# Performance work log

Measured on AMD Instinct MI355X. Metric: run time of the kernel, lower is better.

## Reference

```python
"""Two post-norm (DeepNorm) layers of a hybrid autoregressive decoder trunk.

Per layer:
  1. hybrid token-mixing sublayer: one combined input projection whose columns are
     partitioned into [gMLP u | gMLP v | attn q | attn k | attn v | gate A | gate B].
     Branch A: chunked causal spatial-gating MLP (gMLP SGU, chunks of 128, 8 channel groups).
     Branch B: sliding-window (128) grouped-query attention with rotary and per-head sinks,
     computed in banded 128-query blocks (current + previous key block).
     Each branch is projected to D_MODEL, merged by per-channel sigmoid gates, then one
     output projection.  x <- LN(alpha*x + mixer(x)).
  2. memory cross-attention (4 heads) into mem.  x <- LN(alpha*x + xattn(x, mem)).
  3. squared-ReLU MLP (4*D_MODEL).  x <- LN(alpha*x + mlp(x)).

Inputs: x (BATCH, SEQ, D_MODEL), mem (BATCH, 256, D_MODEL), per-layer parameters stacked on
a leading DEPTH axis.  Output: (BATCH, SEQ, D_MODEL).
"""
import jax, jax.numpy as jnp
from jax import lax

D_MODEL = 2048
BATCH = 4
SEQ = 4096
DEPTH = 2

MEM_LEN = 256
CHUNK = 128
GMLP_WIDTH = 1024
GMLP_GROUPS = 8
GMLP_GROUP_DIM = GMLP_WIDTH // GMLP_GROUPS
N_Q_HEADS = 16
N_KV_HEADS = 4
HEAD_DIM = 64
ATTN_WIDTH = N_Q_HEADS * HEAD_DIM
KV_WIDTH = N_KV_HEADS * HEAD_DIM
WINDOW = 128
ROPE_THETA = 10000.0
X_HEADS = 4
X_HEAD_DIM = 128
X_WIDTH = X_HEADS * X_HEAD_DIM
D_FF = 4 * D_MODEL
LN_EPS = 1e-5
ALPHA = (2 * DEPTH) ** 0.25
BETA = (8 * DEPTH) ** -0.25

OFF_U = GMLP_WIDTH
OFF_V = 2 * GMLP_WIDTH
OFF_Q = OFF_V + ATTN_WIDTH
OFF_K = OFF_Q + KV_WIDTH
OFF_VA = OFF_K + KV_WIDTH
OFF_GA = OFF_VA + D_MODEL
IN_WIDTH = OFF_GA + D_MODEL


def layer_norm(x, g, b):
    xf = x.astype(jnp.float32)
    mu = jnp.mean(xf, axis=-1, keepdims=True)
    var = jnp.mean(jnp.square(xf - mu), axis=-1, keepdims=True)
    y = (xf - mu) * lax.rsqrt(var + LN_EPS)
    return (y * g.astype(jnp.float32) + b.astype(jnp.float32)).astype(x.dtype)


def rope_tables(seq):
    inv = 1.0 / (ROPE_THETA ** (jnp.arange(0, HEAD_DIM, 2, dtype=jnp.float32) / HEAD_DIM))
    pos = jnp.arange(seq, dtype=jnp.float32)
    ang = pos[:, None] * inv[None, :]
    return jnp.cos(ang), jnp.sin(ang)


def apply_rope(x, cos, sin):
    xf = x.astype(jnp.float32)
    x1, x2 = jnp.split(xf, 2, axis=-1)
    c = cos[None, :, None, :]
    s = sin[None, :, None, :]
    return jnp.concatenate([x1 * c - x2 * s, x2 * c + x1 * s], axis=-1).astype(x.dtype)


def chunked_spatial_gating(u, v, ln_g, ln_b, w_s, b_s):
    bsz, seq, _ = u.shape
    n_chunks = seq // CHUNK
    v = layer_norm(v, ln_g, ln_b)
    vc = v.reshape(bsz, n_chunks, CHUNK, GMLP_GROUPS, GMLP_GROUP_DIM)
    causal = jnp.tril(jnp.ones((CHUNK, CHUNK), dtype=bool))
    w = jnp.where(causal[None], w_s, 0.0)
    mixed = jnp.einsum('gts,bnsgc->bntgc', w, vc) + b_s.T[None, None, :, :, None]
    return u * mixed.reshape(bsz, seq, GMLP_WIDTH)


def sliding_window_attention(q, k, v, sinks):
    bsz, seq, _, _ = q.shape
    n_blk = seq // WINDOW
    grp = N_Q_HEADS // N_KV_HEADS
    qb = q.reshape(bsz, n_blk, WINDOW, N_KV_HEADS, grp, HEAD_DIM)
    kb = k.reshape(bsz, n_blk, WINDOW, N_KV_HEADS, HEAD_DIM)
    vb = v.reshape(bsz, n_blk, WINDOW, N_KV_HEADS, HEAD_DIM)
    pad = ((0, 0), (1, 0), (0, 0), (0, 0), (0, 0))
    kk = jnp.concatenate([jnp.pad(kb, pad)[:, :-1], kb], axis=2)
    vv = jnp.concatenate([jnp.pad(vb, pad)[:, :-1], vb], axis=2)
    scores = jnp.einsum('bnqhgd,bnkhd->bnhgqk', qb, kk).astype(jnp.float32) * (HEAD_DIM ** -0.5)
    q_loc = jnp.arange(WINDOW)[:, None]
    k_loc = jnp.arange(2 * WINDOW)[None, :]
    band = (k_loc <= q_loc + WINDOW) & (k_loc > q_loc)
    blk = jnp.arange(n_blk)[:, None, None]
    valid = band[None] & (blk * WINDOW + k_loc[None] - WINDOW >= 0)
    scores = jnp.where(valid[None, :, None, None], scores, -jnp.inf)
    sink = sinks.astype(jnp.float32).reshape(N_KV_HEADS, grp)[None, None, :, :, None, None]
    m = jnp.maximum(jnp.max(scores, axis=-1, keepdims=True), sink)
    p = jnp.exp(scores - m)
    probs = (p / (jnp.sum(p, axis=-1, keepdims=True) + jnp.exp(sink - m))).astype(v.dtype)
    out = jnp.einsum('bnhgqk,bnkhd->bnqhgd', probs, vv)
    return out.reshape(bsz, seq, ATTN_WIDTH)


def hybrid_mixer(x, w_in, b_gate, ln_v_g, ln_v_b, w_s, b_s, sinks, w_br_a, w_br_b, w_o, cos, sin):
    bsz, seq, _ = x.shape
    proj = x @ w_in
    u, v, q, k, va, ga, gb = jnp.split(proj, [OFF_U, OFF_V, OFF_Q, OFF_K, OFF_VA, OFF_GA], axis=-1)
    ya = chunked_spatial_gating(jax.nn.gelu(u), jax.nn.gelu(v), ln_v_g, ln_v_b, w_s, b_s) @ w_br_a
    q = apply_rope(q.reshape(bsz, seq, N_Q_HEADS, HEAD_DIM), cos, sin)
    k = apply_rope(k.reshape(bsz, seq, N_KV_HEADS, HEAD_DIM), cos, sin)
    va = va.reshape(bsz, seq, N_KV_HEADS, HEAD_DIM)
    yb = sliding_window_attention(q, k, va, sinks) @ w_br_b
    merged = jax.nn.sigmoid(ga + b_gate[:D_MODEL]) * ya + jax.nn.sigmoid(gb + b_gate[D_MODEL:]) * yb
    return merged @ w_o


def memory_cross_attention(x, mem, w_xq, w_xkv, w_xo):
    bsz, seq, _ = x.shape
    q = (x @ w_xq).reshape(bsz, seq, X_HEADS, X_HEAD_DIM)
    k, v = jnp.split(mem @ w_xkv, 2, axis=-1)
    k = k.reshape(bsz, MEM_LEN, X_HEADS, X_HEAD_DIM)
    v = v.reshape(bsz, MEM_LEN, X_HEADS, X_HEAD_DIM)
    s = jnp.einsum('bqhd,bkhd->bhqk', q, k).astype(jnp.float32) * (X_HEAD_DIM ** -0.5)
    p = jax.nn.softmax(s, axis=-1).astype(v.dtype)
    o = jnp.einsum('bhqk,bkhd->bqhd', p, v).reshape(bsz, seq, X_WIDTH)
    return o @ w_xo


def squared_relu_mlp(x, w_up, w_down):
    return jnp.square(jax.nn.relu(x @ w_up)) @ w_down


def setup_inputs(seed: int = 0) -> dict:
    key = jax.random.key(seed)
    ks = jax.random.split(key, 26)
    f32 = jnp.float32
    L, D = DEPTH, D_MODEL

    def nrm(k, shape, scale):
        return jax.random.normal(k, shape, f32) * scale

    return {
        "x": nrm(ks[0], (BATCH, SEQ, D), 1.0),
        "mem": nrm(ks[1], (BATCH, MEM_LEN, D), 1.0),
        "w_in": nrm(ks[2], (L, D, IN_WIDTH), D ** -0.5),
        "b_gate": nrm(ks[3], (L, 2 * D), 0.1),
        "ln_v_g": 1.0 + nrm(ks[4], (L, GMLP_WIDTH), 0.02),
        "ln_v_b": nrm(ks[5], (L, GMLP_WIDTH), 0.02),
        "w_s": nrm(ks[6], (L, GMLP_GROUPS, CHUNK, CHUNK), 0.05),
        "b_s": 1.0 + nrm(ks[7], (L, GMLP_GROUPS, CHUNK), 0.1),
        "sinks": nrm(ks[8], (L, N_Q_HEADS), 0.5),
        "w_br_a": nrm(ks[9], (L, GMLP_WIDTH, D), GMLP_WIDTH ** -0.5),
        "w_br_b": nrm(ks[10], (L, ATTN_WIDTH, D), ATTN_WIDTH ** -0.5),
        "w_o": nrm(ks[11], (L, D, D), BETA * D ** -0.5),
        "ln1_g": 1.0 + nrm(ks[12], (L, D), 0.02),
        "ln1_b": nrm(ks[13], (L, D), 0.02),
        "w_xq": nrm(ks[14], (L, D, X_WIDTH), D ** -0.5),
        "w_xkv": nrm(ks[15], (L, D, 2 * X_WIDTH), D ** -0.5),
        "w_xo": nrm(ks[16], (L, X_WIDTH, D), BETA * X_WIDTH ** -0.5),
        "ln2_g": 1.0 + nrm(ks[17], (L, D), 0.02),
        "ln2_b": nrm(ks[18], (L, D), 0.02),
        "w_up": nrm(ks[19], (L, D, D_FF), D ** -0.5),
        "w_down": nrm(ks[20], (L, D_FF, D), BETA * D_FF ** -0.5),
        "ln3_g": 1.0 + nrm(ks[21], (L, D), 0.02),
        "ln3_b": nrm(ks[22], (L, D), 0.02),
    }


def reference(x, mem, w_in, b_gate, ln_v_g, ln_v_b, w_s, b_s, sinks, w_br_a, w_br_b, w_o,
              ln1_g, ln1_b, w_xq, w_xkv, w_xo, ln2_g, ln2_b, w_up, w_down, ln3_g, ln3_b):
    cos, sin = rope_tables(x.shape[1])
    for l in range(DEPTH):
        y = hybrid_mixer(x, w_in[l], b_gate[l], ln_v_g[l], ln_v_b[l], w_s[l], b_s[l], sinks[l],
                         w_br_a[l], w_br_b[l], w_o[l], cos, sin)
        x = layer_norm(ALPHA * x + y, ln1_g[l], ln1_b[l])
        y = memory_cross_attention(x, mem, w_xq[l], w_xkv[l], w_xo[l])
        x = layer_norm(ALPHA * x + y, ln2_g[l], ln2_b[l])
        y = squared_relu_mlp(x, w_up[l], w_down[l])
        x = layer_norm(ALPHA * x + y, ln3_g[l], ln3_b[l])
    return x
```

## Files before the change

kernel.hip:

```cpp
#include <hip/hip_runtime.h>
#include <hip/hip_cooperative_groups.h>
#include <cstdio>
namespace cg = cooperative_groups;

#ifndef LAUNCH_PER_PHASE
#define LAUNCH_PER_PHASE 0
#endif

#define LAS __attribute__((address_space(3)))
typedef unsigned short bf16_t;
typedef short bf16x8 __attribute__((ext_vector_type(8)));
typedef float f32x4 __attribute__((ext_vector_type(4)));
typedef unsigned u32x4 __attribute__((ext_vector_type(4)));
typedef unsigned u32x2 __attribute__((ext_vector_type(2)));

constexpr int M = 16384, D = 2048, SEQ = 4096, NIN = 7680, GW = 1024, AW = 1024, KVW = 256, XW = 512, FF = 8192, MROWS = 1024, DEPTH = 2;
constexpr float ALPHA = 1.4142135623730951f, LN_EPS = 1e-5f;
constexpr int LDS_BYTES = 144384;
constexpr int RS_OFF = 131072, CV_OFF = 135168;
constexpr int NPH = 10;
constexpr int XCD_BAR_WORDS_C = 3456;

constexpr size_t WS_WIN = 0;
constexpr size_t WS_WBRA = WS_WIN + (size_t)NIN * D * 2;
constexpr size_t WS_WBRB = WS_WBRA + (size_t)D * GW * 2;
constexpr size_t WS_WO = WS_WBRB + (size_t)D * AW * 2;
constexpr size_t WS_WXQ = WS_WO + (size_t)D * D * 2;
constexpr size_t WS_WXKV = WS_WXQ + (size_t)XW * D * 2;
constexpr size_t WS_WXO = WS_WXKV + (size_t)2 * XW * D * 2;
constexpr size_t WS_WUP = WS_WXO + (size_t)D * XW * 2;
constexpr size_t WS_WDN = WS_WUP + (size_t)FF * D * 2;
constexpr size_t WS_XB = WS_WDN + (size_t)D * FF * 2;
constexpr size_t WS_R1 = WS_XB + (size_t)M * D * 2;
constexpr size_t R1_GU = 0, R1_GV = R1_GU + (size_t)M * GW * 2, R1_Q = R1_GV + (size_t)M * GW * 2, R1_K = R1_Q + (size_t)M * AW * 2,
                 R1_V = R1_K + (size_t)M * KVW * 2, R1_SA = R1_V + (size_t)M * KVW * 2, R1_SB = R1_SA + (size_t)M * D * 2;
constexpr size_t WS_R2 = WS_R1 + (size_t)M * FF * 2;
constexpr size_t WS_MEMB = WS_R2 + (size_t)M * D * 2;
constexpr size_t WS_XKV = WS_MEMB + (size_t)MROWS * D * 2;
constexpr size_t WS_ROPE = WS_XKV + (size_t)MROWS * 2 * XW * 2;
constexpr size_t WS_BAR = WS_ROPE + (size_t)SEQ * 32 * 2 * 4;
constexpr size_t WS_STATS = WS_BAR + (size_t)XCD_BAR_WORDS_C * 4;
constexpr size_t WS_STATSV = WS_STATS + (size_t)2 * M * 32 * 2 * 4;
constexpr size_t WS_CS = WS_STATSV + (size_t)M * 16 * 2 * 4;
constexpr size_t CS_IN = 0, CS_XQ = CS_IN + (size_t)8 * NIN, CS_UP = CS_XQ + (size_t)8 * XW, CS_END_F = CS_UP + (size_t)8 * FF;
constexpr size_t WS_END = WS_CS + CS_END_F * 4;

struct Params {
    const float* in[23];
    float* out;
    unsigned char* ws;
    int ph_lo, ph_hi;
};

__device__ __forceinline__ unsigned cvt_pk_bf16(float lo, float hi) { unsigned r; asm volatile("v_cvt_pk_bf16_f32 %0, %1, %2" : "=v"(r) : "v"(lo), "v"(hi)); return r; }
__device__ __forceinline__ float bf_lo(unsigned w) { return __uint_as_float(w << 16); }
__device__ __forceinline__ float bf_hi(unsigned w) { return __uint_as_float(w & 0xffff0000u); }
__device__ __forceinline__ float bf2f(bf16_t b) { return __uint_as_float(((unsigned)b) << 16); }
__device__ __forceinline__ bf16_t f2bf(float f) { return (bf16_t)(cvt_pk_bf16(f, 0.f) & 0xffffu); }
__device__ __forceinline__ float gelu_tanh(float x) { const float u = x * (-2.302208198f - 0.1029432397f * x * x); return x * __builtin_amdgcn_rcpf(1.f + __builtin_amdgcn_exp2f(u)); }
__device__ __forceinline__ float sigmoidf_(float x) { return __builtin_amdgcn_rcpf(1.f + __builtin_amdgcn_exp2f(-1.4426950408889634f * x)); }
__device__ __forceinline__ float shflx(float v, int k, int lane) { return __int_as_float(__builtin_amdgcn_ds_bpermute((lane ^ k) << 2, __float_as_int(v))); }
__device__ __forceinline__ float wave_sum(float v, int lane) { for (int o = 32; o >= 1; o >>= 1) v += shflx(v, o, lane); return v; }

namespace pg8 {
constexpr int BM = 256, BK = 64, HALF = 128, HTB = HALF * BK * 2, STAGE_BYTES = 8 * HTB, NXCD = 8, WGM = 4;
constexpr bool SP2 = true;
constexpr bool ALIGN_EPI = true;
__host__ __device__ __forceinline__ int lds_byte(int r, int c) { const int st = (r >> 4) * 2 + (c >> 5), rr = r & 15, cc = c & 31, ob = rr * 64 + cc * 2; return st * 1024 + (ob ^ (((ob >> 9) & 1) << 5)); }
__host__ __device__ __forceinline__ void stage_rc(int b, int& R, int& C) { const int st = b / 1024, sb = b % 1024, swz = sb ^ (((sb >> 9) & 1) << 5); R = (st >> 1) * 16 + swz / 64; C = (st & 1) * 32 + (swz % 64) / 2; }
__host__ __device__ __forceinline__ int perm32(int rho) { const int n = rho >> 4, i = rho & 15; return 8 * (i >> 2) + 4 * n + (i & 3); }
struct Unit { int pm, pn; };
struct Gemm { const bf16_t* A; const bf16_t* Bt; int M, N, K; const bf16_t* A2; const bf16_t* Bt2; };
struct StaticOrder {
    int nM, nN, nwg, G, c, rev;
    __device__ void init(int M_, int N_, int G_, int c_, int rev_ = 0) { nM = M_ / BM; nN = N_ / BM; nwg = nM * nN; G = G_; c = c_; rev = rev_; }
    __device__ bool next(int i, Unit& u) const {
        const int nr = (nwg + G - 1) / G; if (i >= nr) return false;
        const long L = (long)(rev ? nr - 1 - i : i) * G + c; if (L >= nwg) return false;
        int wgid = (int)L; { const int q = nwg / NXCD, r = nwg % NXCD, xcd = wgid % NXCD, off = wgid / NXCD; wgid = (xcd < r ? xcd * (q + 1) : r * (q + 1) + (xcd - r) * q) + off; }
        const int nig = WGM * nN, gid = wgid / nig, fm = gid * WGM, gsz = (nM - fm) < WGM ? (nM - fm) : WGM;
        u.pm = fm + ((wgid % nig) % gsz); u.pn = (wgid % nig) / gsz; return true;
    }
};

template <class Epi>
__device__ __forceinline__ void gemm_phase(LAS unsigned char* lds, const Gemm g, const StaticOrder& S, const Epi& E, const int tid) {
    const int wid = __builtin_amdgcn_readfirstlane(tid >> 6), lane = tid & 63, wr = wid >> 2, wc = wid & 3, fr = lane & 15, fq = lane >> 4;
    const int K = g.K, nt = K / BK, ntt = Epi::TWO ? 2 * nt : nt;
    unsigned voffA[2], voffB[2];
#pragma unroll
    for (int i = 0; i < 2; ++i) { int R, C; stage_rc(tid * 16 + i * 8192, R, C); const int Rb = (R >> 5) * 64 + ((R >> 2) & 3) * 16 + ((R >> 4) & 1) * 4 + (R & 3);
        voffA[i] = (unsigned)(R * K + C) * 2u; voffB[i] = (unsigned)(Rb * K + C) * 2u; }
    const size_t kstep = (size_t)(BK * 2);
    const size_t hstep = (size_t)HALF * K * 2;
    const size_t tstep = 2 * hstep;
    const size_t bhs = (size_t)8 * K * 2;
    const unsigned ldsw = (unsigned)wid * 1024u;
    const int aoff = lds_byte(wr * 64 + fr, fq * 8), boff = lds_byte(wc * 32 + fr, fq * 8);
// ... 381 lines not shown
        *(u32x4*)(dst + i) = pack8(a, b);
    }
}
__device__ __forceinline__ void rope_table(float* tab, const int tid, const int bid) {
    for (int idx = bid * 512 + tid; idx < SEQ * 32; idx += gridDim.x * 512) {
        const int pos = idx >> 5, i = idx & 31;
        double invd = 1.0; for (int k = 0; k < i; ++k) invd *= 0.7498942093324558;
        const float ang = (float)pos * (float)invd;
        const double a = (double)ang, kq = __builtin_rint(a * 0.6366197723675814);
        const double r = (a - kq * 1.5707963267948966) - kq * 6.123233995736766e-17, r2 = r * r;
        const double sn = r * (1.0 + r2 * (-1.0 / 6 + r2 * (1.0 / 120 + r2 * (-1.0 / 5040 + r2 * (1.0 / 362880 + r2 * (-1.0 / 39916800 + r2 * (1.0 / 6227020800.0)))))));
        const double cs = 1.0 + r2 * (-0.5 + r2 * (1.0 / 24 + r2 * (-1.0 / 720 + r2 * (1.0 / 40320 + r2 * (-1.0 / 3628800 + r2 * (1.0 / 479001600 + r2 * (-1.0 / 87178291200.0)))))));
        const int qd = ((int)kq) & 3;
        const double s_ = (qd == 0) ? sn : (qd == 1) ? cs : (qd == 2) ? -sn : -cs;
        const double c_ = (qd == 0) ? cs : (qd == 1) ? -sn : (qd == 2) ? -cs : sn;
        tab[idx * 2] = (float)c_; tab[idx * 2 + 1] = (float)s_;
    }
}
__device__ __forceinline__ void ln_final(const bf16_t* tb, float* out, const float* __restrict__ g, const float* __restrict__ b, const int tid, const int bid) {
    const int wid = tid >> 6, lane = tid & 63;
    u32x4 wn[4];
    int row = bid * 8 + wid;
    if (row < M) {
#pragma unroll
        for (int i = 0; i < 4; ++i) wn[i] = *(const u32x4*)(tb + (size_t)row * D + i * 512 + lane * 8);
    }
    for (; row < M; row += gridDim.x * 8) {
        f32x4 v[8]; float s = 0.f;
#pragma unroll
        for (int i = 0; i < 4; ++i) {
            v[2 * i] = (f32x4){bf_lo(wn[i].x), bf_hi(wn[i].x), bf_lo(wn[i].y), bf_hi(wn[i].y)}; v[2 * i + 1] = (f32x4){bf_lo(wn[i].z), bf_hi(wn[i].z), bf_lo(wn[i].w), bf_hi(wn[i].w)};
            s += ((v[2 * i][0] + v[2 * i][1]) + (v[2 * i][2] + v[2 * i][3])) + ((v[2 * i + 1][0] + v[2 * i + 1][1]) + (v[2 * i + 1][2] + v[2 * i + 1][3]));
        }
        const int rn = row + gridDim.x * 8;
        if (rn < M) {
#pragma unroll
            for (int i = 0; i < 4; ++i) wn[i] = *(const u32x4*)(tb + (size_t)rn * D + i * 512 + lane * 8);
        }
        const float mean = wave_sum(s, lane) * (1.f / D); float q = 0.f;
#pragma unroll
        for (int i = 0; i < 8; ++i) { const f32x4 d = v[i] - mean; q += (d[0] * d[0] + d[1] * d[1]) + (d[2] * d[2] + d[3] * d[3]); }
        const float rstd = __builtin_amdgcn_rsqf(wave_sum(q, lane) * (1.f / D) + LN_EPS);
#pragma unroll
        for (int i = 0; i < 8; ++i) {
            const int c = (i >> 1) * 512 + lane * 8 + (i & 1) * 4;
            const f32x4 gg = *(const f32x4*)(g + c), bb = *(const f32x4*)(b + c);
            *(f32x4*)(out + (size_t)row * D + c) = (v[i] - mean) * rstd * gg + bb;
        }
    }
}
__device__ __forceinline__ bf16x8 as_bf16x8(u32x4 w) { union { u32x4 u; bf16x8 b; } x; x.u = w; return x.b; }
#define MFMA16(a, b, c) __builtin_amdgcn_mfma_f32_16x16x32_bf16((a), (b), (c), 0, 0, 0)

__device__ __forceinline__ void sgu_phase(const bf16_t* gu, const bf16_t* gv, const float* __restrict__ statsv, const float* __restrict__ lng, const float* __restrict__ lnb, const float* __restrict__ wsp, const float* __restrict__ bs,
                                          bf16_t* out, LAS unsigned char* lds, const int tid, const int bid) {
    constexpr int P = 272;
    const int wid = __builtin_amdgcn_readfirstlane(tid >> 6), lane = tid & 63, fr = lane & 15, fq = lane >> 4;
    LAS float* st = (LAS float*)lds; LAS unsigned char* vT = lds + 1024; LAS unsigned char* Wl = vT + 128 * P;
    f32x4 sv0, sv1, wv[8]; u32x4 gvw[4];
#define SGU_LOAD(u) do { const int _g = (u) & 7, _row0 = ((u) >> 8) * SEQ + (((u) >> 3) & 31) * 128; \
        const float* _sp = statsv + ((size_t)(_row0 + (tid >> 2)) * 16 + (tid & 3) * 4) * 2; sv0 = *(const f32x4*)_sp; sv1 = *(const f32x4*)(_sp + 4); \
        _Pragma("unroll") for (int i = 0; i < 4; ++i) gvw[i] = *(const u32x4*)(gv + (size_t)(_row0 + (tid & 127)) * GW + _g * 128 + ((tid >> 7) + 4 * i) * 8); \
        _Pragma("unroll") for (int i = 0; i < 8; ++i) wv[i] = *(const f32x4*)(wsp + ((size_t)_g * 128 + (tid >> 5) + 16 * i) * 128 + (tid & 31) * 4); } while (0)
    if (bid < 1024) SGU_LOAD(bid);
    for (int u = bid; u < 1024; u += gridDim.x) {
        const int g = u & 7, chunk = (u >> 3) & 31, b = u >> 8, row0 = b * SEQ + chunk * 128;
        {
            const int r = tid >> 2, part = tid & 3;
            float s1 = (sv0[0] + sv0[2]) + (sv1[0] + sv1[2]), s2 = (sv0[1] + sv0[3]) + (sv1[1] + sv1[3]);
            s1 += shflx(s1, 1, lane); s1 += shflx(s1, 2, lane); s2 += shflx(s2, 1, lane); s2 += shflx(s2, 2, lane);
            const float mean = s1 * (1.f / GW), var = s2 * (1.f / GW) - mean * mean;
            if (part == 0) { st[2 * r] = mean; st[2 * r + 1] = __builtin_amdgcn_rsqf(var + LN_EPS); }
        }
        __syncthreads();
        {
            const int s = tid & 127; const float mean = st[2 * s], rstd = st[2 * s + 1];
#pragma unroll
            for (int i = 0; i < 4; ++i) {
                const int c8 = (tid >> 7) + 4 * i, col = g * 128 + c8 * 8;
                const u32x4 w = gvw[i];
                const f32x4 g0 = *(const f32x4*)(lng + col), g1 = *(const f32x4*)(lng + col + 4), b0 = *(const f32x4*)(lnb + col), b1 = *(const f32x4*)(lnb + col + 4);
                LAS bf16_t* vp = (LAS bf16_t*)(vT + (c8 * 8) * P) + s;
                vp[0 * (P / 2)] = f2bf((bf_lo(w.x) - mean) * rstd * g0[0] + b0[0]); vp[1 * (P / 2)] = f2bf((bf_hi(w.x) - mean) * rstd * g0[1] + b0[1]);
                vp[2 * (P / 2)] = f2bf((bf_lo(w.y) - mean) * rstd * g0[2] + b0[2]); vp[3 * (P / 2)] = f2bf((bf_hi(w.y) - mean) * rstd * g0[3] + b0[3]);
                vp[4 * (P / 2)] = f2bf((bf_lo(w.z) - mean) * rstd * g1[0] + b1[0]); vp[5 * (P / 2)] = f2bf((bf_hi(w.z) - mean) * rstd * g1[1] + b1[1]);
                vp[6 * (P / 2)] = f2bf((bf_lo(w.w) - mean) * rstd * g1[2] + b1[2]); vp[7 * (P / 2)] = f2bf((bf_hi(w.w) - mean) * rstd * g1[3] + b1[3]);
            }
#pragma unroll
            for (int i = 0; i < 8; ++i) {
                const int t = (tid >> 5) + 16 * i, s4 = (tid & 31) * 4;
                u32x2 pk; pk.x = cvt_pk_bf16(s4 + 0 <= t ? wv[i][0] : 0.f, s4 + 1 <= t ? wv[i][1] : 0.f); pk.y = cvt_pk_bf16(s4 + 2 <= t ? wv[i][2] : 0.f, s4 + 3 <= t ? wv[i][3] : 0.f);
                *(LAS u32x2*)(Wl + t * P + s4 * 2) = pk;
            }
        }
        __syncthreads();
        if (u + (int)gridDim.x < 1024) SGU_LOAD(u + gridDim.x);
        {
            const int tf = wid, nks = (16 * tf + 15) / 32 + 1;
            const int t = 16 * tf + fr; const size_t ro = (size_t)(row0 + t) * GW + g * 128 + 4 * fq; const float bias = bs[g * 128 + t];
            u32x2 guw[8];
#pragma unroll
            for (int cf = 0; cf < 8; ++cf) guw[cf] = *(const u32x2*)(gu + ro + 16 * cf);
            f32x4 acc[8];
#pragma unroll
            for (int cf = 0; cf < 8; ++cf) acc[cf] = (f32x4){0.f, 0.f, 0.f, 0.f};
#pragma unroll
            for (int ks = 0; ks < 4; ++ks)
                if (ks < nks) {
                    const bf16x8 Bf = *(const LAS bf16x8*)(Wl + (16 * tf + fr) * P + (32 * ks + 8 * fq) * 2);
#pragma unroll
                    for (int cf = 0; cf < 8; ++cf) { const bf16x8 Af = *(const LAS bf16x8*)(vT + (16 * cf + fr) * P + (32 * ks + 8 * fq) * 2); acc[cf] = MFMA16(Af, Bf, acc[cf]); }
                }
#pragma unroll
            for (int cf = 0; cf < 8; ++cf) {
                const u32x2 gw = guw[cf];
                u32x2 o; o.x = cvt_pk_bf16(bf_lo(gw.x) * (acc[cf][0] + bias), bf_hi(gw.x) * (acc[cf][1] + bias)); o.y = cvt_pk_bf16(bf_lo(gw.y) * (acc[cf][2] + bias), bf_hi(gw.y) * (acc[cf][3] + bias));
                *(u32x2*)(out + ro + 16 * cf) = o;
            }
        }
    }
    __syncthreads();
#undef SGU_LOAD
}

__device__ __forceinline__ void swa_phase(const bf16_t* q, const bf16_t* kb, const bf16_t* vb, const float* __restrict__ sinks, bf16_t* out, LAS unsigned char* lds, const int tid, const int bid) {
    constexpr int KP = 144, VP = 528;
    const int wid = __builtin_amdgcn_readfirstlane(tid >> 6), lane = tid & 63, fr = lane & 15, fq = lane >> 4;
    LAS unsigned char* Kl = lds; LAS unsigned char* Vt = lds + 256 * KP;
    u32x4 kreg[4], vreg[4];
#define SWA_LOAD(u) do { const int _uu = (gridDim.x == 256) ? ((u) & 7) * 64 + ((u) >> 8) * 32 + (((u) >> 3) & 31) : (u); const int _hkv = (_uu >> 5) & 3, _blk = _uu & 31, _rb = (_uu >> 7) * SEQ + _blk * 128; \
        _Pragma("unroll") for (int i = 0; i < 4; ++i) { const int key = (tid >> 3) + 64 * i; kreg[i] = (u32x4){0u, 0u, 0u, 0u}; \
            if (_blk > 0 || key >= 128) kreg[i] = *(const u32x4*)(kb + (size_t)(_rb - 128 + key) * KVW + _hkv * 64 + (tid & 7) * 8); } \
        _Pragma("unroll") for (int i = 0; i < 4; ++i) { const int key = lane + 64 * i; vreg[i] = (u32x4){0u, 0u, 0u, 0u}; \
            if (_blk > 0 || key >= 128) vreg[i] = *(const u32x4*)(vb + (size_t)(_rb - 128 + key) * KVW + _hkv * 64 + wid * 8); } } while (0)
    if (bid < 512) SWA_LOAD(bid);
    for (int u = bid; u < 512; u += gridDim.x) {
        const int uu = (gridDim.x == 256) ? (u & 7) * 64 + (u >> 8) * 32 + ((u >> 3) & 31) : u;
        const int hkv = (uu >> 5) & 3, blk = uu & 31, b = uu >> 7, rowbase = b * SEQ + blk * 128;
#pragma unroll
        for (int i = 0; i < 4; ++i) {
            const int key = (tid >> 3) + 64 * i, d8 = (tid & 7) * 8;
            *(LAS u32x4*)(Kl + key * KP + d8 * 2) = kreg[i];
        }
#pragma unroll
        for (int i = 0; i < 4; ++i) {
            const int key = lane + 64 * i;
            const u32x4 w = vreg[i];
            LAS bf16_t* vp = (LAS bf16_t*)(Vt + (wid * 8) * VP) + key;
            vp[0 * (VP / 2)] = (bf16_t)(w.x & 0xffffu); vp[1 * (VP / 2)] = (bf16_t)(w.x >> 16); vp[2 * (VP / 2)] = (bf16_t)(w.y & 0xffffu); vp[3 * (VP / 2)] = (bf16_t)(w.y >> 16);
            vp[4 * (VP / 2)] = (bf16_t)(w.z & 0xffffu); vp[5 * (VP / 2)] = (bf16_t)(w.z >> 16); vp[6 * (VP / 2)] = (bf16_t)(w.w & 0xffffu); vp[7 * (VP / 2)] = (bf16_t)(w.w >> 16);
        }
        __syncthreads();
        if (u + (int)gridDim.x < 512) SWA_LOAD(u + gridDim.x);
        const int g = wid >> 1, half = wid & 1, h = hkv * 4 + g;
        const float sink = sinks[h];
        bf16x8 Qa[4], Qb[4];
#pragma unroll
        for (int mf = 0; mf < 4; ++mf) { const bf16_t* qp = q + (size_t)(rowbase + 64 * half + 16 * mf + fr) * AW + h * 64 + fq * 8; Qa[mf] = *(const bf16x8*)qp; Qb[mf] = *(const bf16x8*)(qp + 32); }
#pragma unroll
        for (int mf = 0; mf < 4; ++mf) {
            const int qb = 64 * half + 16 * mf, nb = qb >> 4, ql = qb + fr;
            const bf16x8 Q0 = Qa[mf], Q1 = Qb[mf];
            f32x4 s[9];
#pragma unroll
            for (int n = 0; n < 9; ++n) {
                const LAS unsigned char* kr = Kl + (16 * (nb + n) + fr) * KP + fq * 16;
                const bf16x8 K0 = *(const LAS bf16x8*)kr, K1 = *(const LAS bf16x8*)(kr + 64);
                s[n] = MFMA16(K0, Q0, ((f32x4){0.f, 0.f, 0.f, 0.f})); s[n] = MFMA16(K1, Q1, s[n]);
            }
            float mx = -INFINITY;
#pragma unroll
            for (int n = 0; n < 9; ++n)
#pragma unroll
                for (int j = 0; j < 4; ++j) {
                    const int kl = 16 * (nb + n) + 4 * fq + j;
                    const bool valid = (kl > ql) && (kl <= ql + 128) && (blk > 0 || kl >= 128);
                    s[n][j] = valid ? s[n][j] : -INFINITY; mx = fmaxf(mx, s[n][j]);
                }
            mx = fmaxf(mx, shflx(mx, 16, lane)); mx = fmaxf(mx, shflx(mx, 32, lane)); mx = fmaxf(mx, sink);
            float sum = 0.f;
#pragma unroll
            for (int n = 0; n < 9; ++n)
#pragma unroll
                for (int j = 0; j < 4; ++j) { const float pj = __expf(s[n][j] - mx); s[n][j] = pj; sum += pj; }
            sum += shflx(sum, 16, lane); sum += shflx(sum, 32, lane); sum += __expf(sink - mx);
            f32x4 o[4];
#pragma unroll
            for (int dn = 0; dn < 4; ++dn) o[dn] = (f32x4){0.f, 0.f, 0.f, 0.f};
#pragma unroll
            for (int pr = 0; pr < 5; ++pr) {
                const int n0 = 2 * pr;
                const bf16x8 Pf = as_bf16x8(pack8(s[n0], (n0 + 1 < 9) ? s[n0 + 1 < 9 ? n0 + 1 : 8] : ((f32x4){0.f, 0.f, 0.f, 0.f})));
                const int k0 = 16 * (nb + n0) + 4 * fq, k1 = (n0 + 1 < 9) ? k0 + 16 : k0;
#pragma unroll
                for (int dn = 0; dn < 4; ++dn) {
                    const LAS unsigned char* vr = Vt + (16 * dn + fr) * VP;
                    const u32x2 lo = *(const LAS u32x2*)(vr + k0 * 2), hi = *(const LAS u32x2*)(vr + k1 * 2);
                    o[dn] = MFMA16(as_bf16x8((u32x4){lo.x, lo.y, hi.x, hi.y}), Pf, o[dn]);
                }
            }
            const float inv = 1.f / sum;
            bf16_t* op = out + (size_t)(rowbase + ql) * AW + h * 64 + 4 * fq;
#pragma unroll
            for (int dn = 0; dn < 4; ++dn) { u32x2 w; w.x = cvt_pk_bf16(o[dn][0] * inv, o[dn][1] * inv); w.y = cvt_pk_bf16(o[dn][2] * inv, o[dn][3] * inv); *(u32x2*)(op + 16 * dn) = w; }
        }
        __syncthreads();
    }
}

__device__ __forceinline__ void xatt_phase(const bf16_t* xq, const bf16_t* xk, const bf16_t* xvt, bf16_t* xo, LAS unsigned char* lds, const int tid, const int bid) {
    constexpr int KP = 272, VP = 528;
    const int wid = __builtin_amdgcn_readfirstlane(tid >> 6), lane = tid & 63, fr = lane & 15, fq = lane >> 4;
    LAS unsigned char* Kl = lds; LAS unsigned char* Vt = lds + 256 * KP;
    for (int u0 = bid; u0 < 256; u0 += gridDim.x) {
        const int u = (gridDim.x == 256) ? (u0 & 7) * 32 + (u0 >> 3) : u0;
        const int qt = u & 15, xh = (u >> 4) & 3, b = u >> 6;
        const bf16_t* kbase = xk + (size_t)(b * 256) * XW + xh * 128; const bf16_t* vtbase = xvt + (size_t)(xh * 128) * MROWS + b * 256;
#pragma unroll
        for (int i = 0; i < 8; ++i) {
            const int key = (tid >> 4) + 32 * i, d8 = (tid & 15) * 8;
            *(LAS u32x4*)(Kl + key * KP + d8 * 2) = *(const u32x4*)(kbase + (size_t)key * XW + d8);
        }
#pragma unroll
        for (int i = 0; i < 8; ++i) {
            const int d = tid >> 2, c = 4 * i + (tid & 3);
            *(LAS u32x4*)(Vt + d * VP + c * 16) = *(const u32x4*)(vtbase + (size_t)d * MROWS + c * 8);
        }
        __syncthreads();
        for (int mf = 0; mf < 2; ++mf) {
            const size_t qrow = (size_t)b * SEQ + qt * 256 + wid * 32 + mf * 16 + fr;
            const bf16_t* qp = xq + qrow * XW + xh * 128 + fq * 8;
            bf16x8 Q[4];
#pragma unroll
            for (int ks = 0; ks < 4; ++ks) Q[ks] = *(const bf16x8*)(qp + 32 * ks);
            f32x4 s[16];
#pragma unroll
            for (int n = 0; n < 16; ++n) {
                const LAS unsigned char* kr = Kl + (16 * n + fr) * KP + fq * 16;
                s[n] = (f32x4){0.f, 0.f, 0.f, 0.f};
#pragma unroll
                for (int ks = 0; ks < 4; ++ks) s[n] = MFMA16(*(const LAS bf16x8*)(kr + 64 * ks), Q[ks], s[n]);
            }
            float mx = -INFINITY;
#pragma unroll
            for (int n = 0; n < 16; ++n) mx = fmaxf(mx, fmaxf(fmaxf(s[n][0], s[n][1]), fmaxf(s[n][2], s[n][3])));
            mx = fmaxf(mx, shflx(mx, 16, lane)); mx = fmaxf(mx, shflx(mx, 32, lane));
            float sum = 0.f;
#pragma unroll
            for (int n = 0; n < 16; ++n)
#pragma unroll
                for (int j = 0; j < 4; ++j) { const float pj = __expf(s[n][j] - mx); s[n][j] = pj; sum += pj; }
            sum += shflx(sum, 16, lane); sum += shflx(sum, 32, lane);
            f32x4 o[8];
#pragma unroll
            for (int dn = 0; dn < 8; ++dn) o[dn] = (f32x4){0.f, 0.f, 0.f, 0.f};
#pragma unroll
            for (int pr = 0; pr < 8; ++pr) {
                const bf16x8 Pf = as_bf16x8(pack8(s[2 * pr], s[2 * pr + 1]));
                const int k0 = 32 * pr + 4 * fq;
#pragma unroll
                for (int dn = 0; dn < 8; ++dn) {
                    const LAS unsigned char* vr = Vt + (16 * dn + fr) * VP + k0 * 2;
                    const u32x2 lo = *(const LAS u32x2*)vr, hi = *(const LAS u32x2*)(vr + 32);
                    o[dn] = MFMA16(as_bf16x8((u32x4){lo.x, lo.y, hi.x, hi.y}), Pf, o[dn]);
                }
            }
            const float inv = 1.f / sum;
            bf16_t* op = xo + qrow * XW + xh * 128 + 4 * fq;
// ... 72 lines not shown
    cg::grid_group grid = cg::this_grid();
    volatile LAS unsigned* xb_st = (volatile LAS unsigned*)(lds + LDS_BYTES - 16);
    if (threadIdx.x == 0) { xb_st[0] = 0u; xb_st[1] = 0u; }
    __syncthreads();
    const XcdBarrier xbar = xcd_barrier_post((unsigned*)(p.ws + WS_BAR), xb_st);
    if (p.ph_lo == 0) {
        unsigned char* ws = p.ws; asm volatile("" : "+s"(ws));
        int tid = threadIdx.x; asm volatile("" : "+v"(tid));
        int bid = blockIdx.x; asm volatile("" : "+s"(bid));
        cvt_bf16(p.in[0], (bf16_t*)(ws + WS_XB), (size_t)M * D, tid, bid); cvt_bf16(p.in[1], (bf16_t*)(ws + WS_MEMB), (size_t)MROWS * D, tid, bid); rope_table((float*)(ws + WS_ROPE), tid, bid);
    }
    for (int ph = p.ph_lo; ph < p.ph_hi; ++ph) {
        if (ph > p.ph_lo) { if (p.ph_hi < 0) grid.sync(); else xcd_barrier(xbar); }
        unsigned char* ws = p.ws; asm volatile("" : "+s"(ws));
        int tid = threadIdx.x; asm volatile("" : "+v"(tid));
        int bid = blockIdx.x; asm volatile("" : "+s"(bid));
        int z0 = 0; asm volatile("" : "+s"(z0));
        bf16_t* Wt_in = (bf16_t*)(ws + WS_WIN); bf16_t* Wt_bra = (bf16_t*)(ws + WS_WBRA); bf16_t* Wt_brb = (bf16_t*)(ws + WS_WBRB); bf16_t* Wt_o = (bf16_t*)(ws + WS_WO);
        bf16_t* Wt_xq = (bf16_t*)(ws + WS_WXQ); bf16_t* Wt_xkv = (bf16_t*)(ws + WS_WXKV); bf16_t* Wt_xo = (bf16_t*)(ws + WS_WXO); bf16_t* Wt_up = (bf16_t*)(ws + WS_WUP); bf16_t* Wt_dn = (bf16_t*)(ws + WS_WDN);
        bf16_t* TB = (bf16_t*)(ws + WS_XB);
        bf16_t* GU = (bf16_t*)(ws + WS_R1 + R1_GU); bf16_t* GV = (bf16_t*)(ws + WS_R1 + R1_GV); bf16_t* QB = (bf16_t*)(ws + WS_R1 + R1_Q); bf16_t* KB = (bf16_t*)(ws + WS_R1 + R1_K);
        bf16_t* VB = (bf16_t*)(ws + WS_R1 + R1_V); bf16_t* SA = (bf16_t*)(ws + WS_R1 + R1_SA); bf16_t* SB = (bf16_t*)(ws + WS_R1 + R1_SB); bf16_t* HB = (bf16_t*)(ws + WS_R1);
        bf16_t* MERGED = GU;
        bf16_t* SGUO = (bf16_t*)(ws + WS_R2); bf16_t* ATTO = (bf16_t*)(ws + WS_R2 + (size_t)M * GW * 2); bf16_t* XQ = SGUO; bf16_t* XO = ATTO;
        bf16_t* MEMB = (bf16_t*)(ws + WS_MEMB); bf16_t* XKV = (bf16_t*)(ws + WS_XKV); float* ROPE = (float*)(ws + WS_ROPE);
        float* STATSV = (float*)(ws + WS_STATSV); float* CSB = (float*)(ws + WS_CS);
        float* X = p.out;
        const int G = gridDim.x;
        if (ph == DEPTH * NPH) { ln_final(TB, X, p.in[z0 + 21] + (size_t)(DEPTH - 1) * D, p.in[z0 + 22] + (size_t)(DEPTH - 1) * D, tid, bid); break; }
        const int l = ph / NPH, k = ph % NPH;
        float* ST0 = (float*)(ws + WS_STATS) + (size_t)((3 * l + 0) & 1) * M * 64; float* ST1 = (float*)(ws + WS_STATS) + (size_t)((3 * l + 1) & 1) * M * 64;
        float* ST2 = (float*)(ws + WS_STATS) + (size_t)((3 * l + 2) & 1) * M * 64;
        const float* STP = ST1;
        switch (k) {
        case 0: {
#define VB(start, lo, n) ((bid >= (lo) && bid < (lo) + (n)) ? (bid - (lo) - (start) + 2 * (n)) % (n) : -1)
            conv_wt_fold(p.in[z0 + 14] + (size_t)l * D * XW, Wt_xq, XW, false, p.in[z0 + 12] + (size_t)l * D, p.in[z0 + 13] + (size_t)l * D, CSB + CS_XQ, (LAS float*)lds, tid, VB(0, G - 8, 8), 8);
            if (l == 0) {
                conv_wt(p.in[z0 + 2], Wt_in, D, NIN, true, (LAS float*)lds, tid, VB(0, 0, 248), 248);
                conv_wt(p.in[z0 + 9], Wt_bra, GW, D, false, (LAS float*)lds, tid, VB(216, 0, 248), 248);
                conv_wt(p.in[z0 + 10], Wt_brb, AW, D, false, (LAS float*)lds, tid, VB(96, 0, 248), 248);
                conv_wt(p.in[z0 + 11], Wt_o, D, D, false, (LAS float*)lds, tid, VB(224, 0, 248), 248);
                conv_wt(p.in[z0 + 15], Wt_xkv, D, 2 * XW, false, (LAS float*)lds, tid, VB(232, 0, 248), 248);
                conv_wt(p.in[z0 + 16], Wt_xo, XW, D, false, (LAS float*)lds, tid, VB(112, 0, 248), 248);
            } else {
                conv_wt_fold(p.in[z0 + 2] + (size_t)l * D * NIN, Wt_in, NIN, true, p.in[z0 + 21] + (size_t)(l - 1) * D, p.in[z0 + 22] + (size_t)(l - 1) * D, CSB + CS_IN, (LAS float*)lds, tid, VB(0, 0, 120), 120);
                conv_wt(p.in[z0 + 9] + (size_t)l * GW * D, Wt_bra, GW, D, false, (LAS float*)lds, tid, VB(0, 120, 128), 128);
                conv_wt(p.in[z0 + 10] + (size_t)l * AW * D, Wt_brb, AW, D, false, (LAS float*)lds, tid, VB(0, 120, 128), 128);
                conv_wt(p.in[z0 + 11] + (size_t)l * D * D, Wt_o, D, D, false, (LAS float*)lds, tid, VB(0, 120, 128), 128);
                conv_wt(p.in[z0 + 15] + (size_t)l * D * 2 * XW, Wt_xkv, D, 2 * XW, false, (LAS float*)lds, tid, VB(0, 120, 128), 128);
                conv_wt(p.in[z0 + 16] + (size_t)l * XW * D, Wt_xo, XW, D, false, (LAS float*)lds, tid, VB(64, 120, 128), 128);
            }
#undef VB
        } break;
        case 1: {
            { pg8::Gemm g{TB, Wt_in, M, NIN, D, nullptr, nullptr}; pg8::StaticOrder S; S.init(M, NIN, G, bid);
              EpiIn E{GU, GV, QB, KB, VB, SA, SB, p.in[z0 + 3] + (size_t)l * 2 * D, ROPE, STATSV, Fold{l == 0 ? (const float*)nullptr : STP, CSB + CS_IN, NIN}};
              pg8::gemm_phase<EpiIn>(lds, g, S, E, tid); }
            asm volatile("" : "+v"(tid));
            { pg8::Gemm g{MEMB, Wt_xkv, MROWS, XW, D, nullptr, nullptr}; pg8::StaticOrder S; S.init(MROWS, XW, G, (bid + G / 2) % G);
              EpiB<0> E{XKV, XW, 1.0f, nullptr, Fold{nullptr, nullptr, 0}};
              pg8::gemm_phase<EpiB<0>>(lds, g, S, E, tid); }
            asm volatile("" : "+v"(tid));
            { pg8::Gemm g{Wt_xkv + (size_t)XW * D, MEMB, XW, MROWS, D, nullptr, nullptr}; pg8::StaticOrder S; S.init(XW, MROWS, G, (bid + G / 2 - 8) % G);
              EpiB<0> E{XKV + (size_t)MROWS * XW, MROWS, 1.0f, nullptr, Fold{nullptr, nullptr, 0}};
              pg8::gemm_phase<EpiB<0>>(lds, g, S, E, tid); }
            asm volatile("" : "+v"(tid));
            conv_wt(p.in[z0 + 20] + (size_t)l * FF * D, Wt_dn, FF, D, false, (LAS float*)lds, tid, bid >= 144 ? bid - 144 : -1, G - 144);
        } break;
        case 2: {
            sgu_phase(GU, GV, STATSV, p.in[z0 + 4] + (size_t)l * GW, p.in[z0 + 5] + (size_t)l * GW, p.in[z0 + 6] + (size_t)l * 8 * 128 * 128, p.in[z0 + 7] + (size_t)l * 8 * 128, SGUO, lds, tid, bid);
            asm volatile("" : "+v"(tid));
            swa_phase(QB, KB, VB, p.in[z0 + 8] + (size_t)l * 16, ATTO, lds, tid, bid);
        } break;
        case 3: {
            pg8::Gemm g{SGUO, Wt_bra, M, D, GW, ATTO, Wt_brb}; pg8::StaticOrder S; S.init(M, D, G, bid, 1); EpiBR E{MERGED, SA, SB}; pg8::gemm_phase<EpiBR>(lds, g, S, E, tid); } break;
        case 4: {
            pg8::Gemm g{MERGED, Wt_o, M, D, D, nullptr, nullptr}; pg8::StaticOrder S; S.init(M, D, G, bid, 1);
            EpiRes E{p.in[z0 + 0], nullptr, TB, p.in[z0 + 21] + (size_t)(l > 0 ? l - 1 : 0) * D, p.in[z0 + 22] + (size_t)(l > 0 ? l - 1 : 0) * D, ST0, Fold{l == 0 ? (const float*)nullptr : STP, nullptr, 0}};
            pg8::gemm_phase<EpiRes>(lds, g, S, E, tid); } break;
        case 5: { pg8::Gemm g{TB, Wt_xq, M, XW, D, nullptr, nullptr}; pg8::StaticOrder S; S.init(M, XW, G, bid); EpiB<0> E{XQ, XW, 0.08838834764831845f, nullptr, Fold{ST0, CSB + CS_XQ, XW}}; pg8::gemm_phase<EpiB<0>>(lds, g, S, E, tid);
            asm volatile("" : "+v"(tid));
            conv_wt_fold(p.in[z0 + 19] + (size_t)l * D * FF, Wt_up, FF, false, p.in[z0 + 17] + (size_t)l * D, p.in[z0 + 18] + (size_t)l * D, CSB + CS_UP, (LAS float*)lds, tid, bid >= 128 ? bid - 128 : -1, G - 128); } break;
        case 6: xatt_phase(XQ, XKV, XKV + (size_t)MROWS * XW, XO, lds, tid, bid); break;
        case 7: { pg8::Gemm g{XO, Wt_xo, M, D, XW, nullptr, nullptr}; pg8::StaticOrder S; S.init(M, D, G, bid);
            EpiRes E{nullptr, nullptr, TB, p.in[z0 + 12] + (size_t)l * D, p.in[z0 + 13] + (size_t)l * D, ST1, Fold{ST0, nullptr, 0}}; pg8::gemm_phase<EpiRes>(lds, g, S, E, tid); } break;
        case 8: { pg8::Gemm g{TB, Wt_up, M, FF, D, nullptr, nullptr}; pg8::StaticOrder S; S.init(M, FF, G, bid); EpiB<1> E{HB, FF, 1.f, nullptr, Fold{ST1, CSB + CS_UP, FF}}; pg8::gemm_phase<EpiB<1>>(lds, g, S, E, tid); } break;
        case 9: { pg8::Gemm g{HB, Wt_dn, M, D, FF, nullptr, nullptr}; pg8::StaticOrder S; S.init(M, D, G, bid, 1);
            EpiRes E{nullptr, nullptr, TB, p.in[z0 + 17] + (size_t)l * D, p.in[z0 + 18] + (size_t)l * D, ST2, Fold{ST1, nullptr, 0}}; pg8::gemm_phase<EpiRes>(lds, g, S, E, tid); } break;
        }
    }
}

extern "C" void kernel_launch(void* const* d_in, const int* in_sizes, int n_in, void* d_out, int out_size, void* d_ws, size_t ws_size, hipStream_t stream) {
    static int grid = 0;
    if (grid == 0) {
        if (n_in != 23 || out_size != M * D || ws_size < WS_END) { fprintf(stderr, "kernel_launch: unexpected shapes (n_in %d out %d ws %zu need %zu)\n", n_in, out_size, ws_size, (size_t)WS_END); grid = -1; return; }
        int dev = 0, cus = 0, per_cu = 0;
        hipGetDevice(&dev);
        hipDeviceGetAttribute(&cus, hipDeviceAttributeMultiprocessorCount, dev);
        if (hipFuncSetAttribute((const void*)fwd_kernel, hipFuncAttributeMaxDynamicSharedMemorySize, LDS_BYTES) != hipSuccess) { fprintf(stderr, "kernel_launch: hipFuncSetAttribute failed\n"); grid = -1; return; }
        if (hipOccupancyMaxActiveBlocksPerMultiprocessor(&per_cu, (const void*)fwd_kernel, 512, LDS_BYTES) != hipSuccess || per_cu < 1) { fprintf(stderr, "kernel_launch: occupancy query gave %d\n", per_cu); per_cu = 1; }
        (void)hipGetLastError();
        grid = cus;
    }
    if (grid < 0) return;
    Params p{};
    for (int i = 0; i < 23; ++i) p.in[i] = (const float*)d_in[i];
    p.out = (float*)d_out; p.ws = (unsigned char*)d_ws;
#if LAUNCH_PER_PHASE
    for (int ph = 0; ph < DEPTH * NPH + 1; ++ph) {
        p.ph_lo = ph; p.ph_hi = ph + 1;
        hipLaunchKernelGGL(fwd_kernel, dim3(grid), dim3(512), LDS_BYTES, stream, p);
    }
#else
    p.ph_lo = 0; p.ph_hi = DEPTH * NPH + 1;
    (void)hipMemsetAsync((unsigned char*)d_ws + WS_BAR, 0, (size_t)XCD_BAR_WORDS_C * 4, stream);
    void* args[] = {&p};
    hipError_t e = hipLaunchCooperativeKernel((const void*)fwd_kernel, dim3(grid), dim3(512), args, LDS_BYTES, stream);
    if (e != hipSuccess) fprintf(stderr, "cooperative launch failed: %s (grid %d)\n", hipGetErrorString(e), grid);
#endif
}
```

Baseline: 4.057 ms.

## Pre-convert causal-masked SGU spatial weights to bf16 and simplify work orderings

The per-layer gMLP spatial weights are converted to bf16 once in phase 0, with the causal mask already applied, and stored in a new workspace region. The SGU phase then loads half as many bytes per work unit and copies them straight into LDS without per-element masking or conversion. Separately, the XCD-aware work-index remapping in the sliding-window and cross-attention phases is removed in favour of plain linear ordering. That change alters which heads and blocks share L2 and may affect cache locality.

```diff
diff --git a/kernel.hip b/kernel.hip
--- a/kernel.hip
+++ b/kernel.hip
@@ -43,7 +43,8 @@
 constexpr size_t WS_STATSV = WS_STATS + (size_t)2 * M * 32 * 2 * 4;
 constexpr size_t WS_CS = WS_STATSV + (size_t)M * 16 * 2 * 4;
 constexpr size_t CS_IN = 0, CS_XQ = CS_IN + (size_t)8 * NIN, CS_UP = CS_XQ + (size_t)8 * XW, CS_END_F = CS_UP + (size_t)8 * FF;
-constexpr size_t WS_END = WS_CS + CS_END_F * 4;
+constexpr size_t WS_WSB = WS_CS + CS_END_F * 4;
+constexpr size_t WS_END = WS_WSB + (size_t)8 * 128 * 128 * 2;
 
 struct Params {
     const float* in[23];
@@ -531,16 +532,16 @@
 __device__ __forceinline__ bf16x8 as_bf16x8(u32x4 w) { union { u32x4 u; bf16x8 b; } x; x.u = w; return x.b; }
 #define MFMA16(a, b, c) __builtin_amdgcn_mfma_f32_16x16x32_bf16((a), (b), (c), 0, 0, 0)
 
-__device__ __forceinline__ void sgu_phase(const bf16_t* gu, const bf16_t* gv, const float* __restrict__ statsv, const float* __restrict__ lng, const float* __restrict__ lnb, const float* __restrict__ wsp, const float* __restrict__ bs,
+__device__ __forceinline__ void sgu_phase(const bf16_t* gu, const bf16_t* gv, const float* __restrict__ statsv, const float* __restrict__ lng, const float* __restrict__ lnb, const bf16_t* __restrict__ wsb, const float* __restrict__ bs,
                                           bf16_t* out, LAS unsigned char* lds, const int tid, const int bid) {
     constexpr int P = 272;
     const int wid = __builtin_amdgcn_readfirstlane(tid >> 6), lane = tid & 63, fr = lane & 15, fq = lane >> 4;
     LAS float* st = (LAS float*)lds; LAS unsigned char* vT = lds + 1024; LAS unsigned char* Wl = vT + 128 * P;
-    f32x4 sv0, sv1, wv[8]; u32x4 gvw[4];
+    f32x4 sv0, sv1; u32x4 gvw[4], wvb[4];
 #define SGU_LOAD(u) do { const int _g = (u) & 7, _row0 = ((u) >> 8) * SEQ + (((u) >> 3) & 31) * 128; \
         const float* _sp = statsv + ((size_t)(_row0 + (tid >> 2)) * 16 + (tid & 3) * 4) * 2; sv0 = *(const f32x4*)_sp; sv1 = *(const f32x4*)(_sp + 4); \
         _Pragma("unroll") for (int i = 0; i < 4; ++i) gvw[i] = *(const u32x4*)(gv + (size_t)(_row0 + (tid & 127)) * GW + _g * 128 + ((tid >> 7) + 4 * i) * 8); \
-        _Pragma("unroll") for (int i = 0; i < 8; ++i) wv[i] = *(const f32x4*)(wsp + ((size_t)_g * 128 + (tid >> 5) + 16 * i) * 128 + (tid & 31) * 4); } while (0)
+        _Pragma("unroll") for (int i = 0; i < 4; ++i) wvb[i] = *(const u32x4*)(wsb + ((size_t)_g * 128 + (tid >> 4) + 32 * i) * 128 + (tid & 15) * 8); } while (0)
     if (bid < 1024) SGU_LOAD(bid);
     for (int u = bid; u < 1024; u += gridDim.x) {
         const int g = u & 7, chunk = (u >> 3) & 31, b = u >> 8, row0 = b * SEQ + chunk * 128;
@@ -566,10 +567,9 @@
                 vp[6 * (P / 2)] = f2bf((bf_lo(w.w) - mean) * rstd * g1[2] + b1[2]); vp[7 * (P / 2)] = f2bf((bf_hi(w.w) - mean) * rstd * g1[3] + b1[3]);
             }
 #pragma unroll
-            for (int i = 0; i < 8; ++i) {
-                const int t = (tid >> 5) + 16 * i, s4 = (tid & 31) * 4;
-                u32x2 pk; pk.x = cvt_pk_bf16(s4 + 0 <= t ? wv[i][0] : 0.f, s4 + 1 <= t ? wv[i][1] : 0.f); pk.y = cvt_pk_bf16(s4 + 2 <= t ? wv[i][2] : 0.f, s4 + 3 <= t ? wv[i][3] : 0.f);
-                *(LAS u32x2*)(Wl + t * P + s4 * 2) = pk;
+            for (int i = 0; i < 4; ++i) {
+                const int t = (tid >> 4) + 32 * i, s8 = (tid & 15) * 8;
+                *(LAS u32x4*)(Wl + t * P + s8 * 2) = wvb[i];
             }
         }
         __syncthreads();
@@ -607,15 +607,14 @@
     const int wid = __builtin_amdgcn_readfirstlane(tid >> 6), lane = tid & 63, fr = lane & 15, fq = lane >> 4;
     LAS unsigned char* Kl = lds; LAS unsigned char* Vt = lds + 256 * KP;
     u32x4 kreg[4], vreg[4];
-#define SWA_LOAD(u) do { const int _uu = (gridDim.x == 256) ? ((u) & 7) * 64 + ((u) >> 8) * 32 + (((u) >> 3) & 31) : (u); const int _hkv = (_uu >> 5) & 3, _blk = _uu & 31, _rb = (_uu >> 7) * SEQ + _blk * 128; \
+#define SWA_LOAD(u) do { const int _hkv = (u) & 3, _blk = ((u) >> 2) & 31, _rb = ((u) >> 7) * SEQ + _blk * 128; \
         _Pragma("unroll") for (int i = 0; i < 4; ++i) { const int key = (tid >> 3) + 64 * i; kreg[i] = (u32x4){0u, 0u, 0u, 0u}; \
             if (_blk > 0 || key >= 128) kreg[i] = *(const u32x4*)(kb + (size_t)(_rb - 128 + key) * KVW + _hkv * 64 + (tid & 7) * 8); } \
         _Pragma("unroll") for (int i = 0; i < 4; ++i) { const int key = lane + 64 * i; vreg[i] = (u32x4){0u, 0u, 0u, 0u}; \
             if (_blk > 0 || key >= 128) vreg[i] = *(const u32x4*)(vb + (size_t)(_rb - 128 + key) * KVW + _hkv * 64 + wid * 8); } } while (0)
     if (bid < 512) SWA_LOAD(bid);
     for (int u = bid; u < 512; u += gridDim.x) {
-        const int uu = (gridDim.x == 256) ? (u & 7) * 64 + (u >> 8) * 32 + ((u >> 3) & 31) : u;
-        const int hkv = (uu >> 5) & 3, blk = uu & 31, b = uu >> 7, rowbase = b * SEQ + blk * 128;
+        const int hkv = u & 3, blk = (u >> 2) & 31, b = u >> 7, rowbase = b * SEQ + blk * 128;
 #pragma unroll
         for (int i = 0; i < 4; ++i) {
             const int key = (tid >> 3) + 64 * i, d8 = (tid & 7) * 8;
@@ -691,8 +690,7 @@
     constexpr int KP = 272, VP = 528;
     const int wid = __builtin_amdgcn_readfirstlane(tid >> 6), lane = tid & 63, fr = lane & 15, fq = lane >> 4;
     LAS unsigned char* Kl = lds; LAS unsigned char* Vt = lds + 256 * KP;
-    for (int u0 = bid; u0 < 256; u0 += gridDim.x) {
-        const int u = (gridDim.x == 256) ? (u0 & 7) * 32 + (u0 >> 3) : u0;
+    for (int u = bid; u < 256; u += gridDim.x) {
         const int qt = u & 15, xh = (u >> 4) & 3, b = u >> 6;
         const bf16_t* kbase = xk + (size_t)(b * 256) * XW + xh * 128; const bf16_t* vtbase = xvt + (size_t)(xh * 128) * MROWS + b * 256;
 #pragma unroll
@@ -871,6 +869,15 @@
                 conv_wt(p.in[z0 + 16] + (size_t)l * XW * D, Wt_xo, XW, D, false, (LAS float*)lds, tid, VB(64, 120, 128), 128);
             }
 #undef VB
+            {
+                const float* wsf = p.in[z0 + 6] + (size_t)l * 8 * 128 * 128; bf16_t* wsbp = (bf16_t*)(ws + WS_WSB);
+                for (int idx = bid * 512 + tid; idx < 8 * 128 * 128 / 4; idx += G * 512) {
+                    const int e0 = idx * 4, t = (e0 >> 7) & 127, s4 = e0 & 127;
+                    const f32x4 v = *(const f32x4*)(wsf + e0);
+                    u32x2 pk; pk.x = cvt_pk_bf16(s4 + 0 <= t ? v[0] : 0.f, s4 + 1 <= t ? v[1] : 0.f); pk.y = cvt_pk_bf16(s4 + 2 <= t ? v[2] : 0.f, s4 + 3 <= t ? v[3] : 0.f);
+                    *(u32x2*)(wsbp + e0) = pk;
+                }
+            }
         } break;
         case 1: {
             { pg8::Gemm g{TB, Wt_in, M, NIN, D, nullptr, nullptr}; pg8::StaticOrder S; S.init(M, NIN, G, bid);
@@ -888,7 +895,7 @@
             conv_wt(p.in[z0 + 20] + (size_t)l * FF * D, Wt_dn, FF, D, false, (LAS float*)lds, tid, bid >= 144 ? bid - 144 : -1, G - 144);
         } break;
         case 2: {
-            sgu_phase(GU, GV, STATSV, p.in[z0 + 4] + (size_t)l * GW, p.in[z0 + 5] + (size_t)l * GW, p.in[z0 + 6] + (size_t)l * 8 * 128 * 128, p.in[z0 + 7] + (size_t)l * 8 * 128, SGUO, lds, tid, bid);
+            sgu_phase(GU, GV, STATSV, p.in[z0 + 4] + (size_t)l * GW, p.in[z0 + 5] + (size_t)l * GW, (const bf16_t*)(ws + WS_WSB), p.in[z0 + 7] + (size_t)l * 8 * 128, SGUO, lds, tid, bid);
             asm volatile("" : "+v"(tid));
             swa_phase(QB, KB, VB, p.in[z0 + 8] + (size_t)l * 16, ATTO, lds, tid, bid);
         } break;
```

Result: no change. 4.027 ms (-0.7%).
